# Performance work log

Hardware: AMD Instinct MI355X
Metric: run time of the kernel (lower is better)

## Reference

```python
import jax, jax.numpy as jnp
from jax import lax

D_MODEL = 1024
BATCH = 2
SEQ = 8192
DEPTH = 4
DEC_BATCH = 32
DEC_SEQ = 16
PAST_LEN = 1024

CHUNK = 64
Q_BLOCK = 128
N_MIXERS = 3
N_LAYERS_A = (DEPTH + 2) // 3
N_LAYERS_B = (DEPTH + 1) // 3
N_LAYERS_C = DEPTH // 3
EPS = 1e-6
MLA_HEADS = 16
MLA_Q_LORA = 512
MLA_KV_LORA = 256
MLA_NOPE = 64
MLA_ROPE = 32
MLA_V = 64
ROPE_BASE = 10000.0
MLA_SCALE = (MLA_NOPE + MLA_ROPE) ** -0.5
CMLP_CHUNK = 128
CMLP_WIDTH = 2048
CMLP_GROUPS = 8
DSA_HEADS = 16
DSA_HEAD_DIM = 64
DSA_SCALE = DSA_HEAD_DIM ** -0.5
IDX_HEADS = 8
IDX_DIM = 64
IDX_SCALE = IDX_DIM ** -0.5
TOPK_MAX = 256
D_FF = -(-8 * D_MODEL // (3 * 256)) * 256


def rmsnorm(x, g):
    xf = x.astype(jnp.float32)
    y = xf * lax.rsqrt(jnp.mean(xf * xf, axis=-1, keepdims=True) + EPS)
    return (y * g.astype(jnp.float32)).astype(x.dtype)


def layernorm(x, g, b):
    xf = x.astype(jnp.float32)
    mu = jnp.mean(xf, axis=-1, keepdims=True)
    xc = xf - mu
    y = xc * lax.rsqrt(jnp.mean(xc * xc, axis=-1, keepdims=True) + EPS)
    return (y * g.astype(jnp.float32) + b.astype(jnp.float32)).astype(x.dtype)


def rope(x, pos):
    half = x.shape[-1] // 2
    inv = ROPE_BASE ** (-jnp.arange(half, dtype=jnp.float32) / half)
    ang = pos.astype(jnp.float32)[:, None] * inv[None, :]
    ang = ang.reshape(ang.shape[:1] + (1,) * (x.ndim - 3) + (half,))
    cos, sin = jnp.cos(ang), jnp.sin(ang)
    x1, x2 = x[..., :half].astype(jnp.float32), x[..., half:].astype(jnp.float32)
    return jnp.concatenate([x1 * cos - x2 * sin, x1 * sin + x2 * cos], axis=-1).astype(x.dtype)


def chunk_mask(q_pos, k_pos):
    return (k_pos[None, :] // CHUNK) <= (q_pos[:, None] // CHUNK)


def to_blocks(a):
    b, s = a.shape[:2]
    return jnp.moveaxis(a.reshape((b, s // Q_BLOCK, Q_BLOCK) + a.shape[2:]), 1, 0)


def from_blocks(a):
    a = jnp.moveaxis(a, 0, 1)
    return a.reshape((a.shape[0], a.shape[1] * a.shape[2]) + a.shape[3:])


def swiglu(h, w_in, w_out):
    gu = h @ w_in
    return (jax.nn.silu(gu[..., :D_FF]) * gu[..., D_FF:]) @ w_out


def mla_project(h, pos, w_dq, g_q, w_uq, w_dkv, g_kv, w_ukv):
    c_q = rmsnorm(h @ w_dq, g_q)
    q = jnp.einsum('bsc,chd->bshd', c_q, w_uq)
    q_rope = rope(q[..., MLA_NOPE:], pos)
    q_lat = jnp.einsum('bshn,chn->bshc', q[..., :MLA_NOPE], w_ukv[..., :MLA_NOPE])
    kv = h @ w_dkv
    c_kv = rmsnorm(kv[..., :MLA_KV_LORA], g_kv)
    k_rope = rope(kv[..., MLA_KV_LORA:], pos)
    return q_lat, q_rope, c_kv, k_rope


def mla_attend(q_lat, q_rope, c_kv, k_rope, mask):
    s = (jnp.einsum('bqhc,bkc->bhqk', q_lat, c_kv)
         + jnp.einsum('bqhr,bkr->bhqk', q_rope, k_rope)).astype(jnp.float32) * MLA_SCALE
    p = jax.nn.softmax(jnp.where(mask, s, -jnp.inf), axis=-1).astype(c_kv.dtype)
    return jnp.einsum('bhqk,bkc->bqhc', p, c_kv)


def mla_output(out_lat, w_ukv, w_o):
    v = jnp.einsum('bqhc,chv->bqhv', out_lat, w_ukv[..., MLA_NOPE:])
    return v.reshape(v.shape[:2] + (MLA_HEADS * MLA_V,)) @ w_o


def mla_prompt(h, pos, w_dq, g_q, w_uq, w_dkv, g_kv, w_ukv, w_o):
    q_lat, q_rope, c_kv, k_rope = mla_project(h, pos, w_dq, g_q, w_uq, w_dkv, g_kv, w_ukv)
    nb = h.shape[1] // Q_BLOCK

    def blk(args):
        ql, qr, b0 = args
        q_pos = b0 * Q_BLOCK + jnp.arange(Q_BLOCK)
        return mla_attend(ql, qr, c_kv, k_rope, chunk_mask(q_pos, pos))

    out_lat = from_blocks(lax.map(blk, (to_blocks(q_lat), to_blocks(q_rope), jnp.arange(nb))))
    return mla_output(out_lat, w_ukv, w_o), c_kv, k_rope


def mla_sample(h, pos, c_cache, kr_cache, w_dq, g_q, w_uq, w_dkv, g_kv, w_ukv, w_o):
    q_lat, q_rope, c_new, kr_new = mla_project(h, pos, w_dq, g_q, w_uq, w_dkv, g_kv, w_ukv)
    c_all = jnp.concatenate([c_cache, c_new], axis=1)
    kr_all = jnp.concatenate([kr_cache, kr_new], axis=1)
    mask = jnp.ones((h.shape[1], c_all.shape[1]), dtype=bool)
    out_lat = mla_attend(q_lat, q_rope, c_all, kr_all, mask)
    return mla_output(out_lat, w_ukv, w_o), c_new, kr_new


def chunk_mlp_mix(h, w_in, ln_g, ln_b, w_s, b_s, w_out):
    b, s, _ = h.shape
    n = min(s, CMLP_CHUNK)
    uv = jax.nn.gelu(h @ w_in, approximate=False)
    u = uv[..., :CMLP_WIDTH]
    v = layernorm(uv[..., CMLP_WIDTH:], ln_g, ln_b)
    vg = v.reshape(b, s // n, n, CMLP_GROUPS, CMLP_WIDTH // CMLP_GROUPS)
    w = jnp.tril(w_s[:, :n, :n])
    mixed = jnp.einsum('gts,bcsgd->bctgd', w, vg) + b_s[:, :n].T[:, :, None]
    return (u * mixed.reshape(b, s, CMLP_WIDTH)) @ w_out, v


def dsa_project(h, w_qkv, w_qidx, w_kidx, g_kidx, w_widx):
    b, s, _ = h.shape
    qkv = (h @ w_qkv).reshape(b, s, 3, DSA_HEADS, DSA_HEAD_DIM)
    q_idx = (h @ w_qidx).reshape(b, s, IDX_HEADS, IDX_DIM)
    k_idx = rmsnorm(h @ w_kidx, g_kidx)
    w_idx = (h @ w_widx) * (IDX_HEADS ** -0.5)
    return qkv[:, :, 0], qkv[:, :, 1], qkv[:, :, 2], q_idx, k_idx, w_idx


def dsa_attend(q, q_idx, w_idx, k, v, k_idx, mask, topk):
    logits = jnp.einsum('bqhd,bld->bqhl', q_idx, k_idx).astype(jnp.float32) * IDX_SCALE
    score = jnp.einsum('bqh,bqhl->bql', w_idx.astype(jnp.float32), jax.nn.relu(logits))
    score = jnp.where(mask, score, -jnp.inf)
    sel_score, idx = lax.top_k(score, topk)
    valid = jnp.isfinite(sel_score)
    gather = jax.vmap(lambda kb, ib: kb[ib])
    k_sel, v_sel = gather(k, idx), gather(v, idx)
    s = jnp.einsum('bqhd,bqkhd->bhqk', q, k_sel).astype(jnp.float32) * DSA_SCALE
    p = jax.nn.softmax(jnp.where(valid[:, None], s, -jnp.inf), axis=-1).astype(v.dtype)
    return jnp.einsum('bhqk,bqkhd->bqhd', p, v_sel)


def dsa_output(out, w_o):
    return out.reshape(out.shape[:2] + (DSA_HEADS * DSA_HEAD_DIM,)) @ w_o


def dsa_prompt(h, pos, w_qkv, w_o, w_qidx, w_kidx, g_kidx, w_widx):
    q, k, v, q_idx, k_idx, w_idx = dsa_project(h, w_qkv, w_qidx, w_kidx, g_kidx, w_widx)
    seq = h.shape[1]
    topk = min(TOPK_MAX, seq // 4)

    def blk(args):
        qb, qib, wib, b0 = args
        q_pos = b0 * Q_BLOCK + jnp.arange(Q_BLOCK)
        return dsa_attend(qb, qib, wib, k, v, k_idx, chunk_mask(q_pos, pos), topk)

    out = from_blocks(lax.map(blk, (to_blocks(q), to_blocks(q_idx), to_blocks(w_idx),
                                    jnp.arange(seq // Q_BLOCK))))
    return dsa_output(out, w_o), k, v, k_idx


def dsa_sample(h, k_cache, v_cache, kidx_cache, w_qkv, w_o, w_qidx, w_kidx, g_kidx, w_widx):
    q, k_new, v_new, q_idx, kidx_new, w_idx = dsa_project(h, w_qkv, w_qidx, w_kidx, g_kidx, w_widx)
    k_all = jnp.concatenate([k_cache, k_new], axis=1)
    v_all = jnp.concatenate([v_cache, v_new], axis=1)
    kidx_all = jnp.concatenate([kidx_cache, kidx_new], axis=1)
    n_keys = k_all.shape[1]
    mask = jnp.ones((h.shape[1], n_keys), dtype=bool)
    out = dsa_attend(q, q_idx, w_idx, k_all, v_all, kidx_all, mask, min(TOPK_MAX, n_keys // 4))
    return dsa_output(out, w_o), k_new, v_new, kidx_new


def setup_inputs(seed: int = 0) -> dict:
    key = jax.random.key(seed)
    ks = iter(jax.random.split(key, 64))

    def nrm(shape, scale=1.0):
        return jax.random.normal(next(ks), shape, jnp.float32) * scale

    def gain(shape):
        return 1.0 + 0.05 * nrm(shape)

    NA, NB, NC, D = N_LAYERS_A, N_LAYERS_B, N_LAYERS_C, D_MODEL
    return {
        'x_prompt': nrm((BATCH, SEQ, D)),
        'x_sample': nrm((DEC_BATCH, DEC_SEQ, D)),
        'cache_mla_ckv': nrm((NA, DEC_BATCH, PAST_LEN, MLA_KV_LORA)),
        'cache_mla_krope': nrm((NA, DEC_BATCH, PAST_LEN, MLA_ROPE)),
        'cache_dsa_k': nrm((NC, DEC_BATCH, PAST_LEN, DSA_HEADS, DSA_HEAD_DIM)),
        'cache_dsa_v': nrm((NC, DEC_BATCH, PAST_LEN, DSA_HEADS, DSA_HEAD_DIM)),
        'cache_dsa_kidx': nrm((NC, DEC_BATCH, PAST_LEN, IDX_DIM)),
        'norm_mix': gain((DEPTH, D)),
        'norm_ffn': gain((DEPTH, D)),
        'norm_final': gain((D,)),
        'mla_w_dq': nrm((NA, D, MLA_Q_LORA), D ** -0.5),
        'mla_g_q': gain((NA, MLA_Q_LORA)),
        'mla_w_uq': nrm((NA, MLA_Q_LORA, MLA_HEADS, MLA_NOPE + MLA_ROPE), MLA_Q_LORA ** -0.5),
        'mla_w_dkv': nrm((NA, D, MLA_KV_LORA + MLA_ROPE), D ** -0.5),
        'mla_g_kv': gain((NA, MLA_KV_LORA)),
        'mla_w_ukv': nrm((NA, MLA_KV_LORA, MLA_HEADS, MLA_NOPE + MLA_V), MLA_KV_LORA ** -0.5),
        'mla_w_o': nrm((NA, MLA_HEADS * MLA_V, D), (MLA_HEADS * MLA_V) ** -0.5),
        'cmlp_w_in': nrm((NB, D, 2 * CMLP_WIDTH), D ** -0.5),
        'cmlp_ln_g': gain((NB, CMLP_WIDTH)),
        'cmlp_ln_b': nrm((NB, CMLP_WIDTH), 0.02),
        'cmlp_w_s': nrm((NB, CMLP_GROUPS, CMLP_CHUNK, CMLP_CHUNK), CMLP_CHUNK ** -0.5),
        'cmlp_b_s': gain((NB, CMLP_GROUPS, CMLP_CHUNK)),
        'cmlp_w_out': nrm((NB, CMLP_WIDTH, D), CMLP_WIDTH ** -0.5),
        'dsa_w_qkv': nrm((NC, D, 3 * DSA_HEADS * DSA_HEAD_DIM), D ** -0.5),
        'dsa_w_o': nrm((NC, DSA_HEADS * DSA_HEAD_DIM, D), (DSA_HEADS * DSA_HEAD_DIM) ** -0.5),
        'dsa_w_qidx': nrm((NC, D, IDX_HEADS * IDX_DIM), D ** -0.5),
        'dsa_w_kidx': nrm((NC, D, IDX_DIM), D ** -0.5),
        'dsa_g_kidx': gain((NC, IDX_DIM)),
        'dsa_w_widx': nrm((NC, D, IDX_HEADS), D ** -0.5),
        'ffn_w_in': nrm((DEPTH, D, 2 * D_FF), D ** -0.5),
        'ffn_w_out': nrm((DEPTH, D_FF, D), D_FF ** -0.5),
    }


def reference(x_prompt, x_sample, cache_mla_ckv, cache_mla_krope, cache_dsa_k, cache_dsa_v, cache_dsa_kidx,
              norm_mix, norm_ffn, norm_final,
# ... rest of the reference not shown
```

## Files before the change

### kernel.hip

```cpp
#include <hip/hip_runtime.h>
#include <hip/hip_cooperative_groups.h>
#include <cstdio>
#include <cstring>
#include <cmath>
namespace cg = cooperative_groups;

typedef unsigned short bf16_t;
using bf16x8 = __attribute__((ext_vector_type(8))) short;
using f32x16 = __attribute__((ext_vector_type(16))) float;
using f32x2v = __attribute__((ext_vector_type(2))) float;
using bf2v = __attribute__((ext_vector_type(2))) __bf16;
#define DI __device__ __forceinline__
#define MFMA32(a, b, c) __builtin_amdgcn_mfma_f32_32x32x16_bf16((a), (b), (c), 0, 0, 0)

constexpr int TP = 16384, TS = 512, T = TP + TS;
constexpr int NT = 512;
constexpr int SPAD = 1088, NKS = 1040;
constexpr int KROWS = TP + 32 * SPAD;
constexpr int DFF = 2816;
constexpr float LOG2E = 1.4426950408889634f;
constexpr float EPS = 1e-6f;

constexpr size_t OFF_X = 0;
constexpr size_t OFF_H = OFF_X + (size_t)T * 1024 * 4;
// ... 39 lines not shown
constexpr size_t W_TRIL = W_FF + 4 * WF_SZ;
static_assert(W_TRIL + 131072 == W_ELEMS, "w");

constexpr size_t O_YP = 0;
constexpr size_t O_YS = O_YP + (size_t)TP * 1024;
constexpr size_t O_CKVP = O_YS + (size_t)TS * 1024;
constexpr size_t O_KRP = O_CKVP + (size_t)2 * TP * 256;
constexpr size_t O_CKVS = O_KRP + (size_t)2 * TP * 32;
constexpr size_t O_KRS = O_CKVS + (size_t)2 * TS * 256;
constexpr size_t O_CVS = O_KRS + (size_t)2 * TS * 32;
constexpr size_t O_DKP = O_CVS + (size_t)TS * 2048;
constexpr size_t O_DVP = O_DKP + (size_t)TP * 1024;
constexpr size_t O_DIP = O_DVP + (size_t)TP * 1024;
constexpr size_t O_DKS = O_DIP + (size_t)TP * 64;
constexpr size_t O_DVS = O_DKS + (size_t)TS * 1024;
constexpr size_t O_DIS = O_DVS + (size_t)TS * 1024;
constexpr size_t O_END = O_DIS + (size_t)TS * 64;

constexpr int NJOBS = 25;
struct Job { const float* src; bf16_t* dst; int nsrc, k, ndst, mode, tile0, pad; };
struct Params {
  const float* in[31];
  float* out;
  unsigned char* ws;
  Job jobs[NJOBS];
  int total_tiles, ph_lo, ph_hi, pad;
  double inv_freq[16];
};

#define CAS __attribute__((address_space(4)))
typedef const CAS Params CParams;
#define PREF const CAS Params&
DI unsigned pack2(float a, float b) { f32x2v v = {a, b}; bf2v r = __builtin_convertvector(v, bf2v); return __builtin_bit_cast(unsigned, r); }
DI bf16_t tobf(float a) { return (bf16_t)(pack2(a, 0.f) & 0xffffu); }
DI float frombf(bf16_t v) { return __uint_as_float(((unsigned)v) << 16); }
DI float bflo(unsigned u) { return __uint_as_float(u << 16); }
DI float bfhi(unsigned u) { return __uint_as_float(u & 0xffff0000u); }
DI float shflx(float v, int m, int lane) { return __int_as_float(__builtin_amdgcn_ds_bpermute((lane ^ m) << 2, __float_as_int(v))); }
DI float wave_sum(float v, int lane) {
#pragma unroll
  for (int o = 32; o >= 1; o >>= 1) v += shflx(v, o, lane);
  return v;
}
DI int ltid(int wv) { unsigned m1 = ~0u; asm volatile("" : "+s"(m1)); int t = (wv << 6) | (int)__builtin_amdgcn_mbcnt_hi(m1, __builtin_amdgcn_mbcnt_lo(m1, 0u)); asm volatile("" : "+v"(t)); return t; }
DI int crow(int i, int h) { return (i & 3) + 8 * (i >> 2) + 4 * h; }
DI int rowmap(int t) { if (t < TP) return t; int u = t - TP; return TP + (u >> 4) * SPAD + 1024 + (u & 15); }
DI int tokpos(int t) { return t < TP ? (t & 8191) : 1024 + ((t - TP) & 15); }

DI void transpose_tile(const float* __restrict__ src, int src_ld, int ncols, bf16_t* __restrict__ dst, int dst_ld,
                       int n0, int k0, int mode, float* sm, int tid, bool active) {
  const int nl = (tid & 15) * 4, kq = tid >> 4;
  const int n = n0 + nl;
  int c;
  if (mode == 0) c = n < ncols ? n : -1;
  else { int tt = n >> 5, r = n & 31; int f = tt * 16 + (r & 15); c = (r < 16) ? f : DFF + f; }
  if (active) {
    float4 v[4];
#pragma unroll
    for (int i = 0; i < 4; ++i) {
      int kk = kq + 16 * i;
      v[i] = (c >= 0) ? *(const float4*)(src + (size_t)(k0 + kk) * src_ld + c) : make_float4(0.f, 0.f, 0.f, 0.f);
    }
#pragma unroll
    for (int i = 0; i < 4; ++i) {
      int kk = kq + 16 * i;
      float* d = sm + kk * 65 + nl;
      d[0] = v[i].x; d[1] = v[i].y; d[2] = v[i].z; d[3] = v[i].w;
    }
  }
  __syncthreads();
  if (active) {
    const int kp = (tid & 31) * 2, nr = tid >> 5;
#pragma unroll 4
    for (int i = 0; i < 8; ++i) {
      int nn = nr + 8 * i;
      float a = sm[kp * 65 + nn], b = sm[(kp + 1) * 65 + nn];
      *(unsigned*)(dst + (size_t)(n0 + nn) * dst_ld + k0 + kp) = pack2(a, b);
    }
  }
  __syncthreads();
}

enum { E_F32 = 0, E_RESID, E_SWIGLU, E_GELU, E_MLAQ, E_MLAKV, E_DSA };
struct EArgs {
  float* f0; float* f1; float* f2; float* f3; float* f4; float* f5; float* f6;
  bf16_t* b0; bf16_t* b1; bf16_t* b2; bf16_t* b3;
  const float* rope;
};
using f32x4v = __attribute__((ext_vector_type(4))) float;
#define LAS __attribute__((address_space(3)))
constexpr int G_HT = 128 * 64;
DI int lds_byte(int r, int c) {
  int st = (r >> 4) * 2 + (c >> 5), rr = r & 15, cc = c & 31, ob = rr * 64 + cc * 2;
  return st * 1024 + (ob ^ (((ob >> 9) & 1) << 5));
}
DI void stage_rc(int b, int& R, int& C) {
  int st = b >> 10, sb = b & 1023, swz = sb ^ (((sb >> 9) & 1) << 5);
  R = (st >> 1) * 16 + (swz >> 6); C = (st & 1) * 32 + ((swz & 63) >> 1);
}

template <int EPI, bool ATOM>
DI void epi16(const EArgs& ea, int row0, int gb, int fr, const f32x4v& v0, const f32x4v& v1) {
  if constexpr (EPI == E_F32) {
#pragma unroll
    for (int j = 0; j < 4; ++j) { float* o = ea.f0 + (size_t)(row0 + j) * 1024 + gb + fr; o[0] = v0[j]; o[16] = v1[j]; }
  } else if constexpr (EPI == E_RESID) {
#pragma unroll
    for (int j = 0; j < 4; ++j) { float* o = ea.f0 + (size_t)(row0 + j) * 1024 + gb + fr;
      if constexpr (ATOM) { unsafeAtomicAdd(o, v0[j]); unsafeAtomicAdd(o + 16, v1[j]); } else { o[0] += v0[j]; o[16] += v1[j]; } }
  } else if constexpr (EPI == E_SWIGLU) {
    const int f = (gb >> 1) + fr;
#pragma unroll
    for (int j = 0; j < 4; ++j) { float g = v0[j], u = v1[j]; ea.b0[(size_t)(row0 + j) * DFF + f] = tobf(g / (1.f + __expf(-g)) * u); }
  } else if constexpr (EPI == E_GELU) {
    bf16_t* dstp = (gb < 2048) ? (ea.b0 + gb + fr) : (ea.b1 + (gb - 2048) + fr);
#pragma unroll
    for (int j = 0; j < 4; ++j) {
      float x = v0[j], y = v1[j];
      dstp[(size_t)(row0 + j) * 2048] = tobf(0.5f * x * (1.f + erff(x * 0.70710678118654752f)));
      dstp[(size_t)(row0 + j) * 2048 + 16] = tobf(0.5f * y * (1.f + erff(y * 0.70710678118654752f)));
    }
  } else if constexpr (EPI == E_MLAQ) {
    const float qs = 0.10206207261596577f * LOG2E;
    const bool is_rope = (gb % 96) == 64;
#pragma unroll
    for (int j = 0; j < 4; ++j) {
      const int row = row0 + j;
      float o0 = v0[j], o1 = v1[j];
      if (is_rope) {
        float2 cs = *(const float2*)(ea.rope + ((size_t)tokpos(row) * 16 + fr) * 2);
        o0 = v0[j] * cs.x - v1[j] * cs.y; o1 = v0[j] * cs.y + v1[j] * cs.x;
      }
      bf16_t* o = ea.b0 + (size_t)row * 1536 + gb + fr;
      o[0] = tobf(o0 * qs); o[16] = tobf(o1 * qs);
    }
  } else if constexpr (EPI == E_MLAKV) {
    const int head = gb >> 7, c0 = gb & 127;
    if (c0 < 64) {
#pragma unroll
      for (int j = 0; j < 4; ++j) { bf16_t* o = ea.b0 + (size_t)(row0 + j) * 1024 + head * 64 + c0 + fr; o[0] = tobf(v0[j]); o[16] = tobf(v1[j]); }
    } else {
      const int d = c0 - 64 + fr;
      size_t off;
      if (row0 < TP) { int b = row0 >> 13, s = row0 & 8191; off = ((size_t)((b * 16 + head) * 64 + d)) * 8192 + s;
        uint2 pk; pk.x = pack2(v0[0], v0[1]); pk.y = pack2(v0[2], v0[3]); *(uint2*)(ea.b1 + off) = pk;
        pk.x = pack2(v1[0], v1[1]); pk.y = pack2(v1[2], v1[3]); *(uint2*)(ea.b1 + off + (size_t)16 * 8192) = pk;
      } else { int u = row0 - TP; int b = u / SPAD, s = u - b * SPAD; off = (size_t)TP * 1024 + ((size_t)((b * 16 + head) * 64 + d)) * SPAD + s;
        uint2 pk; pk.x = pack2(v0[0], v0[1]); pk.y = pack2(v0[2], v0[3]); *(uint2*)(ea.b1 + off) = pk;
        pk.x = pack2(v1[0], v1[1]); pk.y = pack2(v1[2], v1[3]); *(uint2*)(ea.b1 + off + (size_t)16 * SPAD) = pk;
      }
    }
  } else if constexpr (EPI == E_DSA) {
    if (gb < 1024) {
      const float qs = 0.125f * LOG2E;
#pragma unroll
      for (int j = 0; j < 4; ++j) { bf16_t* o = ea.b0 + (size_t)(row0 + j) * 1024 + gb + fr; o[0] = tobf(v0[j] * qs); o[16] = tobf(v1[j] * qs); }
    } else if (gb < 2048) {
      const int c = gb - 1024 + fr;
#pragma unroll
      for (int j = 0; j < 4; ++j) {
        const int row = row0 + j;
        float* o = (row < TP) ? ea.f0 + (size_t)row * 1024 + c : ea.f1 + (size_t)(row - TP) * 1024 + c;
        o[0] = v0[j]; o[16] = v1[j];
        bf16_t* ob = ea.b1 + (size_t)rowmap(row) * 1024 + c;
        ob[0] = tobf(v0[j]); ob[16] = tobf(v1[j]);
      }
    } else if (gb < 3072) {
      const int c = gb - 2048 + fr, head = c >> 6, d = c & 63;
#pragma unroll
      for (int j = 0; j < 4; ++j) {
        const int row = row0 + j;
        float* o = (row < TP) ? ea.f2 + (size_t)row * 1024 + c : ea.f3 + (size_t)(row - TP) * 1024 + c;
        o[0] = v0[j]; o[16] = v1[j];
      }
      size_t off, dstr;
      if (row0 < TP) { int b = row0 >> 13, s = row0 & 8191; off = ((size_t)((b * 16 + head) * 64 + d)) * 8192 + s; dstr = 8192; }
      else { int u = row0 - TP; int b = u >> 4, s = 1024 + (u & 15); off = (size_t)TP * 1024 + ((size_t)((b * 16 + head) * 64 + d)) * SPAD + s; dstr = SPAD; }
      uint2 pk; pk.x = pack2(v0[0], v0[1]); pk.y = pack2(v0[2], v0[3]); *(uint2*)(ea.b2 + off) = pk;
      pk.x = pack2(v1[0], v1[1]); pk.y = pack2(v1[2], v1[3]); *(uint2*)(ea.b2 + off + 16 * dstr) = pk;
    } else if (gb < 3584) {
      const int c = gb - 3072 + fr;
#pragma unroll
      for (int j = 0; j < 4; ++j) { bf16_t* o = ea.b3 + (size_t)(row0 + j) * 512 + c; o[0] = tobf(v0[j] * 0.125f); o[16] = tobf(v1[j] * 0.125f); }
    } else if (gb < 3648) {
      const int c = gb - 3584 + fr;
#pragma unroll
      for (int j = 0; j < 4; ++j) { float* o = ea.f4 + (size_t)(row0 + j) * 64 + c; o[0] = v0[j]; o[16] = v1[j]; }
    } else if (gb == 3648) {
      if (fr < 8) {
#pragma unroll
        for (int j = 0; j < 4; ++j) ea.f5[(size_t)(row0 + j) * 8 + fr] = v0[j] * 0.35355339059327379f;
      }
    }
  }
}

template <int EPI, bool ATOM>
DI void gemm256_tile(const bf16_t* __restrict__ A, const bf16_t* __restrict__ Bt, const int K, const int kt0, const int nt, const int brow, const int bcol,
                     const EArgs& ea, unsigned char* smem, int wv) {
  bf16_t* shm = (bf16_t*)smem;
  const int tid = ltid(wv);
#define SA(b, h) (shm + ((b) * 2 + (h)) * G_HT)
#define SB(b, h) (shm + (4 + (b) * 2 + (h)) * G_HT)
#define STAGE(P, BASE, br, kt) do { const char* _gb = (const char*)((BASE) + (long)(br) * K + (long)((kt) + kt0) * 64); \
    __builtin_amdgcn_global_load_lds((const unsigned*)(_gb + voff0), (LAS unsigned*)((char*)(P) + tid * 16), 16, 0, 0); \
    __builtin_amdgcn_global_load_lds((const unsigned*)(_gb + voff1), (LAS unsigned*)((char*)(P) + tid * 16 + 8192), 16, 0, 0); } while (0)
#define LDA(dst, b, h) _Pragma("unroll") for (int m = 0; m < 4; ++m) _Pragma("unroll") for (int k = 0; k < 2; ++k) \
    dst[m][k] = *reinterpret_cast<const bf16x8*>((char*)SA(b, h) + lds_byte(wr * 64 + m * 16 + fr, k * 32 + fq * 8))
#define LDB(dst, b, h) _Pragma("unroll") for (int n = 0; n < 2; ++n) _Pragma("unroll") for (int k = 0; k < 2; ++k) \
    dst[n][k] = *reinterpret_cast<const bf16x8*>((char*)SB(b, h) + lds_byte(wc * 32 + n * 16 + fr, k * 32 + fq * 8))
#define MMA(ai, bj, At_, Bt_) do { __builtin_amdgcn_s_setprio(1); \
    _Pragma("unroll") for (int m = 0; m < 4; ++m) _Pragma("unroll") for (int n = 0; n < 2; ++n) _Pragma("unroll") for (int k = 0; k < 2; ++k) \
      acc[ai][bj][m][n] = __builtin_amdgcn_mfma_f32_16x16x32_bf16(At_[m][k], Bt_[n][k], acc[ai][bj][m][n], 0, 0, 0); \
    __builtin_amdgcn_s_setprio(0); } while (0)
#define WAIT_V(n) asm volatile("s_waitcnt vmcnt(" #n ")" ::: "memory")
#define WAIT_L(n) asm volatile("s_waitcnt lgkmcnt(" #n ")" ::: "memory")
#define BAR __builtin_amdgcn_s_barrier()
#define SCHED __builtin_amdgcn_sched_barrier(0)
  const int wid = tid >> 6, lane = tid & 63, wr = wid >> 2, wc = wid & 3, fr = lane & 15, fq = lane >> 4;
  unsigned voff0, voff1;
  { int r_, c_; stage_rc(tid * 16, r_, c_); voff0 = (unsigned)(r_ * K + c_) * 2u; stage_rc(tid * 16 + 8192, r_, c_); voff1 = (unsigned)(r_ * K + c_) * 2u; }
  f32x4v acc[2][2][4][2];
#pragma unroll
  for (int a = 0; a < 2; ++a)
#pragma unroll
    for (int b = 0; b < 2; ++b)
#pragma unroll
      for (int m = 0; m < 4; ++m)
#pragma unroll
        for (int n = 0; n < 2; ++n) acc[a][b][m][n] = (f32x4v){0.f, 0.f, 0.f, 0.f};
  bf16x8 At[4][2], B0[2][2], B1[2][2];
  const int HALF = 128;
  WAIT_V(0); WAIT_L(0); BAR;
  STAGE(SB(0, 0), Bt, bcol, 0); STAGE(SA(0, 0), A, brow, 0);
  STAGE(SB(0, 1), Bt, bcol + HALF, 0); STAGE(SA(0, 1), A, brow + HALF, 0);
  if (wr == 1) BAR;
  WAIT_V(4); BAR;
  STAGE(SB(1, 0), Bt, bcol, 1); STAGE(SA(1, 0), A, brow, 1); STAGE(SB(1, 1), Bt, bcol + HALF, 1);
  WAIT_V(6); BAR;
  for (int t = 0; t < nt - 2; t += 2) {
    LDB(B0, 0, 0); SCHED; LDA(At, 0, 0); STAGE(SA(1, 1), A, brow + HALF, t + 1);
    WAIT_L(8); BAR; WAIT_L(0); MMA(0, 0, At, B0); BAR; SCHED;
    LDB(B1, 0, 1); STAGE(SB(0, 0), Bt, bcol, t + 2);
    BAR; WAIT_L(0); MMA(0, 1, At, B1); BAR;
// ... 450 lines not shown
        int qt = 31 - (u >> 5), bh = u & 31, b = bh >> 4, h = bh & 15;
        int q0 = b * 8192 + qt * 256;
        attn8_unit<64, false, true>(Q + (size_t)q0 * 1024 + h * 64, 1024, 256,
                                    KK + (size_t)(b * 8192) * 1024 + h * 64, 1024, nullptr,
                                    VT + (size_t)((b * 16 + h) * 64) * 8192, 8192, 8192,
                                    2 * qt + 2, 4 * qt + 1 + (w >> 1), 1 << 30, BM + (size_t)q0 * 256,
                                    AO + (size_t)q0 * 1024 + h * 64, smem, wv);
      } else {
        int v = u - 1024, b = v >> 4, h = v & 15;
        int q0 = TP + b * 16;
        attn8_unit<64, false, true>(Q + (size_t)q0 * 1024 + h * 64, 1024, 16,
                                    KK + (size_t)(TP + b * SPAD) * 1024 + h * 64, 1024, nullptr,
                                    VT + (size_t)TP * 1024 + (size_t)((b * 16 + h) * 64) * SPAD, SPAD, SPAD,
                                    9, (w == 0) ? 17 : 0, NKS, BM + (size_t)q0 * 256,
                                    AO + (size_t)q0 * 1024 + h * 64, smem, wv);
      }
    }
  }
}

constexpr int CAP = 128;
DI int score_bin(float s) {
  unsigned u = __float_as_uint(s);
  int e = (int)((u & 0x7fffffffu) >> 19);
  int m = min(max(e, 1840), 2095) - 1840;
  return (u >> 31) ? (255 - m) : (256 + m);
}

DI void idx_unit(const bf16_t* __restrict__ QI, const float* __restrict__ WI, int q_row0, int nq,
                 const bf16_t* __restrict__ KI, int L, unsigned* __restrict__ BM, unsigned char* smem, int wv) {
  const int tid = ltid(wv), lane = tid & 63, w = tid >> 6, lr = lane & 31, lh = lane >> 5;
  bf16_t* Qs = (bf16_t*)smem;
  float* Ws = (float*)(smem + 36864);
  unsigned* hist = (unsigned*)(smem + 36864 + 1024);
  float* cand_s = (float*)hist;
  int* cand_i = (int*)(smem + 36864 + 1024 + 16384);
  int* bstar = (int*)(smem + 36864 + 1024 + 32768);
  int* need = bstar + 32;
  int* ncand = need + 32;
  __syncthreads();
#pragma unroll
  for (int i = 0; i < 4; ++i) {
    int v = tid + i * NT;
    int hd = v >> 8, q = (v >> 3) & 31, c = (v & 7) * 8;
    int qq = q < nq ? q : 0;
    *(uint4*)(Qs + (hd * 32 + q) * 72 + c) = *(const uint4*)(QI + (size_t)(q_row0 + qq) * 512 + hd * 64 + c);
  }
  if (tid < 256) { int hd = tid >> 5, q = tid & 31; int qq = q < nq ? q : 0; Ws[hd * 32 + q] = WI[(size_t)(q_row0 + qq) * 8 + hd]; }
  for (int i = tid; i < 32 * 256; i += NT) hist[i] = 0u;
  if (tid < 32) { bstar[tid] = -1; need[tid] = 0; ncand[tid] = 0; }
  __syncthreads();
  const int ntile = (L + 255) >> 8;
  const bool do_select = L > 256;
  for (int pass = do_select ? 0 : 1; pass < 2; ++pass) {
    for (int kt = 0; kt < ntile; ++kt) {
      const int key0 = kt * 256 + w * 32;
      if (key0 < L) {
        const int key = key0 + lr;
        bf16x8 kf[4];
#pragma unroll
        for (int s = 0; s < 4; ++s) kf[s] = *(const bf16x8*)(KI + (size_t)key * 64 + s * 16 + lh * 8);
        float sc[16];
#pragma unroll
        for (int i = 0; i < 16; ++i) sc[i] = 0.f;
#pragma unroll 1
        for (int hd = 0; hd < 8; ++hd) {
          f32x16 acc;
#pragma unroll
          for (int i = 0; i < 16; ++i) acc[i] = 0.f;
#pragma unroll
          for (int s = 0; s < 4; ++s) {
            bf16x8 qf = *(const bf16x8*)(Qs + (hd * 32 + lr) * 72 + s * 16 + lh * 8);
            acc = MFMA32(qf, kf[s], acc);
          }
#pragma unroll
          for (int g = 0; g < 4; ++g) {
            float4 wv = *(const float4*)(Ws + hd * 32 + 8 * g + 4 * lh);
            sc[4 * g + 0] += wv.x * fmaxf(acc[4 * g + 0], 0.f);
            sc[4 * g + 1] += wv.y * fmaxf(acc[4 * g + 1], 0.f);
            sc[4 * g + 2] += wv.z * fmaxf(acc[4 * g + 2], 0.f);
            sc[4 * g + 3] += wv.w * fmaxf(acc[4 * g + 3], 0.f);
          }
        }
        const bool kvalid = key < L;
        if (pass == 0) {
#pragma unroll
          for (int i = 0; i < 16; ++i) {
            int q = crow(i, lh);
            if (kvalid) { int b = score_bin(sc[i]); atomicAdd(&hist[q * 256 + (b >> 1)], (b & 1) ? 65536u : 1u); }
          }
        } else {
#pragma unroll
          for (int i = 0; i < 16; ++i) {
            int q = crow(i, lh);
            int b = score_bin(sc[i]);
            int bs = bstar[q];
            bool sel = kvalid && (b > bs);
            bool cnd = kvalid && (b == bs);
            unsigned long long bal = __ballot(sel);
            if (lr == 0 && q < nq) BM[(size_t)(q_row0 + q) * 256 + (key0 >> 5)] = (unsigned)(bal >> (32 * lh));
            if (cnd) {
              int pos = atomicAdd(&ncand[q], 1);
              if (pos < CAP) { cand_s[q * CAP + pos] = sc[i]; cand_i[q * CAP + pos] = key; }
            }
          }
        }
      }
    }
    __syncthreads();
    if (pass == 0) {
      for (int qi = 0; qi < 4; ++qi) {
        const int q = w * 4 + qi;
        unsigned hw[4];
#pragma unroll
        for (int k = 0; k < 4; ++k) hw[k] = hist[q * 256 + 255 - 4 * lane - k];
        int cnt = 0;
#pragma unroll
        for (int k = 0; k < 4; ++k) cnt += (int)(hw[k] >> 16) + (int)(hw[k] & 0xffffu);
        int pre = cnt;
#pragma unroll
        for (int o = 1; o < 64; o <<= 1) { int t = __builtin_amdgcn_ds_bpermute(((lane - o) & 63) << 2, pre); if (lane >= o) pre += t; }
        unsigned long long bal = __ballot(pre >= 256);
        if (bal != 0ull) {
          int fl = __ffsll((long long)bal) - 1;
          if (lane == fl) {
            int running = pre - cnt;
            int bsel = -1, above = 0;
#pragma unroll
            for (int k = 0; k < 4; ++k) {
              int chi = (int)(hw[k] >> 16), clo = (int)(hw[k] & 0xffffu);
              if (bsel < 0) { if (running + chi >= 256) { bsel = 511 - 8 * lane - 2 * k; above = running; } else running += chi; }
              if (bsel < 0) { if (running + clo >= 256) { bsel = 510 - 8 * lane - 2 * k; above = running; } else running += clo; }
            }
            bstar[q] = bsel; need[q] = 256 - above;
          }
        }
      }
      __syncthreads();
    }
  }
  __threadfence();
  __syncthreads();
  if (do_select) {
    for (int pi = tid; pi < 32 * CAP; pi += NT) {
      int q = pi / CAP, c = pi - q * CAP;
      int n = min(ncand[q], CAP);
      if (c < n && q < nq) {
        float sv = cand_s[q * CAP + c]; int iv = cand_i[q * CAP + c];
        int rank = 0;
        for (int j = 0; j < n; ++j) {
          float sj = cand_s[q * CAP + j]; int ij = cand_i[q * CAP + j];
          rank += (sj > sv || (sj == sv && ij < iv)) ? 1 : 0;
        }
        if (rank < need[q]) atomicOr(&BM[(size_t)(q_row0 + q) * 256 + (iv >> 5)], 1u << (iv & 31));
      }
    }
// ... 242 lines not shown
        attn_phase<false>(p, smem, bid, nblk, wv);
      PHASE_END
      PHASE_BEGIN(6)
        EArgs ea{}; ea.f0 = X;
        gemm_phase<E_RESID>((const bf16_t*)(R + D_AO), Wb + W_DS + WD_O, T, 1024, 1024, ea, smem, 0, bid, nblk, wv);
      PHASE_END
    }
    PHASE_BEGIN(1)
      rmsnorm_rows(X, p.in[8] + L * 1024, H, nullptr, nullptr, bid, nblk, wv);
    PHASE_END
    PHASE_BEGIN(15)
      EArgs ea{}; ea.b0 = (bf16_t*)(R + 0);
      gemm_phase<E_SWIGLU>(H, Wb + W_FF + (size_t)L * WF_SZ + WF_IN, T, 2 * DFF, 1024, ea, smem, 0, bid, nblk, wv);
    PHASE_END
    PHASE_BEGIN(6)
      EArgs ea{}; ea.f0 = X;
      gemm_phase<E_RESID>((const bf16_t*)(R + 0), Wb + W_FF + (size_t)L * WF_SZ + WF_OUT, T, 1024, DFF, ea, smem, 0, bid, nblk, wv);
    PHASE_END
  }
  PHASE_BEGIN(1)
    rmsnorm_rows(X, p.in[9], nullptr, p.out + O_YP, p.out + O_YS, bid, nblk, wv);
  PHASE_END
}

extern "C" void kernel_launch(void* const* d_in, const int* in_sizes, int n_in,
                              void* d_out, int out_size, void* d_ws, size_t ws_size,
                              hipStream_t stream) {
  constexpr int kLds = 128 * 1024 + 64;
  static int grid_blocks = 0;
  if (!grid_blocks) {
    int dev = 0, cus = 0, per_cu = 0;
    (void)hipGetDevice(&dev);
    (void)hipDeviceGetAttribute(&cus, hipDeviceAttributeMultiprocessorCount, dev);
    (void)hipFuncSetAttribute((const void*)mega, hipFuncAttributeMaxDynamicSharedMemorySize, kLds);
    (void)hipOccupancyMaxActiveBlocksPerMultiprocessor(&per_cu, (const void*)mega, NT, kLds);
    if (per_cu < 1) per_cu = 1;
    if (per_cu > 1) per_cu = 1;
    grid_blocks = cus * per_cu;
    fprintf(stderr, "grid %d (cus %d per_cu %d) ws %zu need %zu out %d need %zu\n", grid_blocks, cus, per_cu, ws_size, (size_t)WS_NEED, out_size, (size_t)O_END);
  }
  if (ws_size < WS_NEED || n_in != 31 || (size_t)out_size != O_END) { fprintf(stderr, "kernel_launch: bad sizes\n"); return; }
  Params p;
  memset(&p, 0, sizeof(p));
  for (int i = 0; i < 31; ++i) p.in[i] = (const float*)d_in[i];
  p.out = (float*)d_out; p.ws = (unsigned char*)d_ws;
  bf16_t* Wb = (bf16_t*)((unsigned char*)d_ws + OFF_W);
  int nj = 0, tiles = 0;
  auto add = [&](const float* src, int nsrc, int k, bf16_t* dst, int ndst, int mode) {
    Job& jb = p.jobs[nj++]; jb.src = src; jb.dst = dst; jb.nsrc = nsrc; jb.k = k; jb.ndst = ndst; jb.mode = mode; jb.tile0 = tiles; jb.pad = 0;
    tiles += (ndst / 64) * (k / 64);
  };
  for (int j = 0; j < 2; ++j) {
    bf16_t* Wm = Wb + W_MLA + (size_t)j * WM_SZ;
    add(p.in[10] + (size_t)j * 1024 * 512, 512, 1024, Wm + WM_D, 512, 0);
    add(p.in[13] + (size_t)j * 1024 * 288, 288, 1024, Wb + W_MLA + (size_t)j * WM_SZ + WM_D + (size_t)512 * 1024, 512, 0);
    add(p.in[12] + (size_t)j * 512 * 1536, 1536, 512, Wb + W_MLA + (size_t)j * WM_SZ + WM_UQ, 1536, 0);
    add(p.in[15] + (size_t)j * 256 * 2048, 2048, 256, Wb + W_MLA + (size_t)j * WM_SZ + WM_UKV, 2048, 0);
    add(p.in[16] + (size_t)j * 1024 * 1024, 1024, 1024, Wb + W_MLA + (size_t)j * WM_SZ + WM_O, 1024, 0);
  }
  add(p.in[17], 4096, 1024, Wb + W_CM + WC_IN, 4096, 0);
  add(p.in[22], 1024, 2048, Wb + W_CM + WC_OUT, 1024, 0);
  add(p.in[23], 3072, 1024, Wb + W_DS + WD_P, 3072, 0);
  add(p.in[25], 512, 1024, Wb + W_DS + WD_P + (size_t)3072 * 1024, 512, 0);
  add(p.in[26], 64, 1024, Wb + W_DS + WD_P + (size_t)3584 * 1024, 64, 0);
  add(p.in[28], 8, 1024, Wb + W_DS + WD_P + (size_t)3648 * 1024, 192, 0);
  add(p.in[24], 1024, 1024, Wb + W_DS + WD_O, 1024, 0);
  for (int i = 0; i < 4; ++i) {
    add(p.in[29] + (size_t)i * 1024 * 5632, 5632, 1024, Wb + W_FF + (size_t)i * WF_SZ + WF_IN, 5632, 1);
    add(p.in[30] + (size_t)i * 2816 * 1024, 1024, 2816, Wb + W_FF + (size_t)i * WF_SZ + WF_OUT, 1024, 0);
  }
  p.total_tiles = tiles;
  for (int i = 0; i < 16; ++i) p.inv_freq[i] = pow(10000.0, -(double)i / 16.0);
  p.ph_lo = 0; p.ph_hi = 1000;
  (void)hipMemsetAsync((unsigned char*)d_ws + OFF_BAR, 0, 16384, stream);
  void* args[] = {&p};
  hipError_t e = hipLaunchCooperativeKernel((const void*)mega, dim3(grid_blocks), dim3(NT), args, kLds, stream);
  if (e != hipSuccess) fprintf(stderr, "coop launch failed: %s\n", hipGetErrorString(e));
}
```

Baseline: 5.191 ms.

## Interleave weight columns so GEMM epilogues store adjacent pairs; batch DSA candidate appends

A new weight-transpose mode interleaves the output columns of each 32-column group, so every lane's two MFMA accumulator values now belong to adjacent columns. Most epilogues then write one float2 or packed bf16 pair instead of two scattered scalars. Separately, the DSA indexer top-k loop prefetches the next key tile into registers, caches the threshold bins in registers, and replaces per-lane atomic candidate appends with ballot and popcount batched atomics. The aim is fewer and wider global stores and fewer LDS atomics, at the cost of more register pressure and more complex index mapping.

Result: no change. 5.179 ms (-0.2%).

```diff
diff --git a/kernel.hip b/kernel.hip
--- a/kernel.hip
+++ b/kernel.hip
@@ -115,8 +115,11 @@
   const int nl = (tid & 15) * 4, kq = tid >> 4;
   const int n = n0 + nl;
   int c;
-  if (mode == 0) c = n < ncols ? n : -1;
+  if (mode != 1) c = n < ncols ? n : -1;
   else { int tt = n >> 5, r = n & 31; int f = tt * 16 + (r & 15); c = (r < 16) ? f : DFF + f; }
+  int dr[4];
+#pragma unroll
+  for (int e = 0; e < 4; ++e) { int col = nl + e; dr[e] = (mode == 2) ? ((col & 32) + (col & 1) * 16 + ((col & 31) >> 1)) : col; }
   if (active) {
     float4 v[4];
 #pragma unroll
@@ -127,8 +130,8 @@
 #pragma unroll
     for (int i = 0; i < 4; ++i) {
       int kk = kq + 16 * i;
-      float* d = sm + kk * 65 + nl;
-      d[0] = v[i].x; d[1] = v[i].y; d[2] = v[i].z; d[3] = v[i].w;
+      float* d = sm + kk * 65;
+      d[dr[0]] = v[i].x; d[dr[1]] = v[i].y; d[dr[2]] = v[i].z; d[dr[3]] = v[i].w;
     }
   }
   __syncthreads();
@@ -166,22 +169,22 @@
 DI void epi16(const EArgs& ea, int row0, int gb, int fr, const f32x4v& v0, const f32x4v& v1) {
   if constexpr (EPI == E_F32) {
 #pragma unroll
-    for (int j = 0; j < 4; ++j) { float* o = ea.f0 + (size_t)(row0 + j) * 1024 + gb + fr; o[0] = v0[j]; o[16] = v1[j]; }
+    for (int j = 0; j < 4; ++j) *(float2*)(ea.f0 + (size_t)(row0 + j) * 1024 + gb + 2 * fr) = make_float2(v0[j], v1[j]);
   } else if constexpr (EPI == E_RESID) {
 #pragma unroll
-    for (int j = 0; j < 4; ++j) { float* o = ea.f0 + (size_t)(row0 + j) * 1024 + gb + fr;
-      if constexpr (ATOM) { unsafeAtomicAdd(o, v0[j]); unsafeAtomicAdd(o + 16, v1[j]); } else { o[0] += v0[j]; o[16] += v1[j]; } }
+    for (int j = 0; j < 4; ++j) { float* o = ea.f0 + (size_t)(row0 + j) * 1024 + gb + 2 * fr;
+      if constexpr (ATOM) { unsafeAtomicAdd(o, v0[j]); unsafeAtomicAdd(o + 1, v1[j]); }
+      else { float2 x = *(float2*)o; x.x += v0[j]; x.y += v1[j]; *(float2*)o = x; } }
   } else if constexpr (EPI == E_SWIGLU) {
     const int f = (gb >> 1) + fr;
 #pragma unroll
     for (int j = 0; j < 4; ++j) { float g = v0[j], u = v1[j]; ea.b0[(size_t)(row0 + j) * DFF + f] = tobf(g / (1.f + __expf(-g)) * u); }
   } else if constexpr (EPI == E_GELU) {
-    bf16_t* dstp = (gb < 2048) ? (ea.b0 + gb + fr) : (ea.b1 + (gb - 2048) + fr);
+    bf16_t* dstp = (gb < 2048) ? (ea.b0 + gb + 2 * fr) : (ea.b1 + (gb - 2048) + 2 * fr);
 #pragma unroll
     for (int j = 0; j < 4; ++j) {
       float x = v0[j], y = v1[j];
-      dstp[(size_t)(row0 + j) * 2048] = tobf(0.5f * x * (1.f + erff(x * 0.70710678118654752f)));
-      dstp[(size_t)(row0 + j) * 2048 + 16] = tobf(0.5f * y * (1.f + erff(y * 0.70710678118654752f)));
+      *(unsigned*)(dstp + (size_t)(row0 + j) * 2048) = pack2(0.5f * x * (1.f + erff(x * 0.70710678118654752f)), 0.5f * y * (1.f + erff(y * 0.70710678118654752f)));
     }
   } else if constexpr (EPI == E_MLAQ) {
     const float qs = 0.10206207261596577f * LOG2E;
@@ -201,58 +204,54 @@
     const int head = gb >> 7, c0 = gb & 127;
     if (c0 < 64) {
 #pragma unroll
-      for (int j = 0; j < 4; ++j) { bf16_t* o = ea.b0 + (size_t)(row0 + j) * 1024 + head * 64 + c0 + fr; o[0] = tobf(v0[j]); o[16] = tobf(v1[j]); }
+      for (int j = 0; j < 4; ++j) *(unsigned*)(ea.b0 + (size_t)(row0 + j) * 1024 + head * 64 + c0 + 2 * fr) = pack2(v0[j], v1[j]);
     } else {
-      const int d = c0 - 64 + fr;
-      size_t off;
-      if (row0 < TP) { int b = row0 >> 13, s = row0 & 8191; off = ((size_t)((b * 16 + head) * 64 + d)) * 8192 + s;
-        uint2 pk; pk.x = pack2(v0[0], v0[1]); pk.y = pack2(v0[2], v0[3]); *(uint2*)(ea.b1 + off) = pk;
-        pk.x = pack2(v1[0], v1[1]); pk.y = pack2(v1[2], v1[3]); *(uint2*)(ea.b1 + off + (size_t)16 * 8192) = pk;
-      } else { int u = row0 - TP; int b = u / SPAD, s = u - b * SPAD; off = (size_t)TP * 1024 + ((size_t)((b * 16 + head) * 64 + d)) * SPAD + s;
-        uint2 pk; pk.x = pack2(v0[0], v0[1]); pk.y = pack2(v0[2], v0[3]); *(uint2*)(ea.b1 + off) = pk;
-        pk.x = pack2(v1[0], v1[1]); pk.y = pack2(v1[2], v1[3]); *(uint2*)(ea.b1 + off + (size_t)16 * SPAD) = pk;
-      }
+      const int d = c0 - 64 + 2 * fr;
+      size_t off, dstr;
+      if (row0 < TP) { int b = row0 >> 13, s = row0 & 8191; off = ((size_t)((b * 16 + head) * 64 + d)) * 8192 + s; dstr = 8192; }
+      else { int u = row0 - TP; int b = u / SPAD, s = u - b * SPAD; off = (size_t)TP * 1024 + ((size_t)((b * 16 + head) * 64 + d)) * SPAD + s; dstr = SPAD; }
+      uint2 pk; pk.x = pack2(v0[0], v0[1]); pk.y = pack2(v0[2], v0[3]); *(uint2*)(ea.b1 + off) = pk;
+      pk.x = pack2(v1[0], v1[1]); pk.y = pack2(v1[2], v1[3]); *(uint2*)(ea.b1 + off + dstr) = pk;
     }
   } else if constexpr (EPI == E_DSA) {
     if (gb < 1024) {
       const float qs = 0.125f * LOG2E;
 #pragma unroll
-      for (int j = 0; j < 4; ++j) { bf16_t* o = ea.b0 + (size_t)(row0 + j) * 1024 + gb + fr; o[0] = tobf(v0[j] * qs); o[16] = tobf(v1[j] * qs); }
+      for (int j = 0; j < 4; ++j) *(unsigned*)(ea.b0 + (size_t)(row0 + j) * 1024 + gb + 2 * fr) = pack2(v0[j] * qs, v1[j] * qs);
     } else if (gb < 2048) {
-      const int c = gb - 1024 + fr;
+      const int c = gb - 1024 + 2 * fr;
 #pragma unroll
       for (int j = 0; j < 4; ++j) {
         const int row = row0 + j;
         float* o = (row < TP) ? ea.f0 + (size_t)row * 1024 + c : ea.f1 + (size_t)(row - TP) * 1024 + c;
-        o[0] = v0[j]; o[16] = v1[j];
-        bf16_t* ob = ea.b1 + (size_t)rowmap(row) * 1024 + c;
-        ob[0] = tobf(v0[j]); ob[16] = tobf(v1[j]);
+        *(float2*)o = make_float2(v0[j], v1[j]);
+        *(unsigned*)(ea.b1 + (size_t)rowmap(row) * 1024 + c) = pack2(v0[j], v1[j]);
       }
     } else if (gb < 3072) {
-      const int c = gb - 2048 + fr, head = c >> 6, d = c & 63;
+      const int c = gb - 2048 + 2 * fr, head = c >> 6, d = c & 63;
 #pragma unroll
       for (int j = 0; j < 4; ++j) {
         const int row = row0 + j;
         float* o = (row < TP) ? ea.f2 + (size_t)row * 1024 + c : ea.f3 + (size_t)(row - TP) * 1024 + c;
-        o[0] = v0[j]; o[16] = v1[j];
+        *(float2*)o = make_float2(v0[j], v1[j]);
       }
       size_t off, dstr;
       if (row0 < TP) { int b = row0 >> 13, s = row0 & 8191; off = ((size_t)((b * 16 + head) * 64 + d)) * 8192 + s; dstr = 8192; }
       else { int u = row0 - TP; int b = u >> 4, s = 1024 + (u & 15); off = (size_t)TP * 1024 + ((size_t)((b * 16 + head) * 64 + d)) * SPAD + s; dstr = SPAD; }
       uint2 pk; pk.x = pack2(v0[0], v0[1]); pk.y = pack2(v0[2], v0[3]); *(uint2*)(ea.b2 + off) = pk;
-      pk.x = pack2(v1[0], v1[1]); pk.y = pack2(v1[2], v1[3]); *(uint2*)(ea.b2 + off + 16 * dstr) = pk;
+      pk.x = pack2(v1[0], v1[1]); pk.y = pack2(v1[2], v1[3]); *(uint2*)(ea.b2 + off + dstr) = pk;
     } else if (gb < 3584) {
-      const int c = gb - 3072 + fr;
-#pragma unroll
-      for (int j = 0; j < 4; ++j) { bf16_t* o = ea.b3 + (size_t)(row0 + j) * 512 + c; o[0] = tobf(v0[j] * 0.125f); o[16] = tobf(v1[j] * 0.125f); }
+      const int c = gb - 3072 + 2 * fr;
+#pragma unroll
+      for (int j = 0; j < 4; ++j) *(unsigned*)(ea.b3 + (size_t)(row0 + j) * 512 + c) = pack2(v0[j] * 0.125f, v1[j] * 0.125f);
     } else if (gb < 3648) {
-      const int c = gb - 3584 + fr;
-#pragma unroll
-      for (int j = 0; j < 4; ++j) { float* o = ea.f4 + (size_t)(row0 + j) * 64 + c; o[0] = v0[j]; o[16] = v1[j]; }
+      const int c = gb - 3584 + 2 * fr;
+#pragma unroll
+      for (int j = 0; j < 4; ++j) *(float2*)(ea.f4 + (size_t)(row0 + j) * 64 + c) = make_float2(v0[j], v1[j]);
     } else if (gb == 3648) {
-      if (fr < 8) {
-#pragma unroll
-        for (int j = 0; j < 4; ++j) ea.f5[(size_t)(row0 + j) * 8 + fr] = v0[j] * 0.35355339059327379f;
+      if (fr < 4) {
+#pragma unroll
+        for (int j = 0; j < 4; ++j) *(float2*)(ea.f5 + (size_t)(row0 + j) * 8 + 2 * fr) = make_float2(v0[j] * 0.35355339059327379f, v1[j] * 0.35355339059327379f);
       }
     }
   }
@@ -809,14 +808,28 @@
   __syncthreads();
   const int ntile = (L + 255) >> 8;
   const bool do_select = L > 256;
+  int bsr[16];
+  { int m1_ = -1; asm volatile("" : "+v"(m1_));
+#pragma unroll
+    for (int i = 0; i < 16; ++i) bsr[i] = m1_; }
   for (int pass = do_select ? 0 : 1; pass < 2; ++pass) {
+    if (pass == 1) {
+#pragma unroll
+      for (int i = 0; i < 16; ++i) bsr[i] = bstar[crow(i, lh)];
+    }
+    bf16x8 kn0, kn1, kn2, kn3;
+    { const bf16_t* kp = KI + (size_t)(w * 32 + lr) * 64 + lh * 8;
+      kn0 = *(const bf16x8*)(kp); kn1 = *(const bf16x8*)(kp + 16); kn2 = *(const bf16x8*)(kp + 32); kn3 = *(const bf16x8*)(kp + 48); }
     for (int kt = 0; kt < ntile; ++kt) {
       const int key0 = kt * 256 + w * 32;
+      bf16x8 kf[4];
+      kf[0] = kn0; kf[1] = kn1; kf[2] = kn2; kf[3] = kn3;
+      if (key0 + 256 < L) {
+        const bf16_t* kp = KI + (size_t)(key0 + 256 + lr) * 64 + lh * 8;
+        kn0 = *(const bf16x8*)(kp); kn1 = *(const bf16x8*)(kp + 16); kn2 = *(const bf16x8*)(kp + 32); kn3 = *(const bf16x8*)(kp + 48);
+      }
       if (key0 < L) {
         const int key = key0 + lr;
-        bf16x8 kf[4];
-#pragma unroll
-        for (int s = 0; s < 4; ++s) kf[s] = *(const bf16x8*)(KI + (size_t)key * 64 + s * 16 + lh * 8);
         float sc[16];
 #pragma unroll
         for (int i = 0; i < 16; ++i) sc[i] = 0.f;
@@ -847,18 +860,38 @@
             if (kvalid) { int b = score_bin(sc[i]); atomicAdd(&hist[q * 256 + (b >> 1)], (b & 1) ? 65536u : 1u); }
           }
         } else {
+          unsigned myword = 0u, cmask = 0u;
+          unsigned long long any = 0ull;
 #pragma unroll
           for (int i = 0; i < 16; ++i) {
-            int q = crow(i, lh);
-            int b = score_bin(sc[i]);
-            int bs = bstar[q];
-            bool sel = kvalid && (b > bs);
-            bool cnd = kvalid && (b == bs);
-            unsigned long long bal = __ballot(sel);
-            if (lr == 0 && q < nq) BM[(size_t)(q_row0 + q) * 256 + (key0 >> 5)] = (unsigned)(bal >> (32 * lh));
-            if (cnd) {
-              int pos = atomicAdd(&ncand[q], 1);
-              if (pos < CAP) { cand_s[q * CAP + pos] = sc[i]; cand_i[q * CAP + pos] = key; }
+            const int b = score_bin(sc[i]);
+            const int bs = bsr[i];
+            const bool sel = kvalid && (b > bs);
+            const bool cnd = kvalid && (b == bs);
+            const unsigned long long bal = __ballot(sel);
+            myword = (lr == i) ? (unsigned)(bal >> (32 * lh)) : myword;
+            any |= __ballot(cnd);
+            cmask |= cnd ? (1u << i) : 0u;
+          }
+          if (lr < 16 && crow(lr, lh) < nq) BM[(size_t)(q_row0 + crow(lr, lh)) * 256 + (key0 >> 5)] = myword;
+          if (any != 0ull) {
+            int base[16];
+#pragma unroll
+            for (int i = 0; i < 16; ++i) {
+              const unsigned long long cbi = __ballot((cmask >> i) & 1u);
+              base[i] = 0;
+              if (lr == 0) base[i] = atomicAdd(&ncand[crow(i, lh)], __popc((unsigned)(cbi >> (32 * lh))));
+            }
+#pragma unroll
+            for (int i = 0; i < 16; ++i) {
+              const unsigned long long cbi = __ballot((cmask >> i) & 1u);
+              const int bb = __builtin_amdgcn_ds_bpermute((lane & 32) << 2, base[i]);
+              if ((cmask >> i) & 1u) {
+                const unsigned hm = (unsigned)(cbi >> (32 * lh));
+                const int pos = bb + __popc(hm & ((1u << lr) - 1u));
+                const int q = crow(i, lh);
+                if (pos < CAP) { cand_s[q * CAP + pos] = sc[i]; cand_i[q * CAP + pos] = key; }
+              }
             }
           }
         }
@@ -1207,22 +1240,22 @@
   };
   for (int j = 0; j < 2; ++j) {
     bf16_t* Wm = Wb + W_MLA + (size_t)j * WM_SZ;
-    add(p.in[10] + (size_t)j * 1024 * 512, 512, 1024, Wm + WM_D, 512, 0);
-    add(p.in[13] + (size_t)j * 1024 * 288, 288, 1024, Wb + W_MLA + (size_t)j * WM_SZ + WM_D + (size_t)512 * 1024, 512, 0);
+    add(p.in[10] + (size_t)j * 1024 * 512, 512, 1024, Wm + WM_D, 512, 2);
+    add(p.in[13] + (size_t)j * 1024 * 288, 288, 1024, Wb + W_MLA + (size_t)j * WM_SZ + WM_D + (size_t)512 * 1024, 512, 2);
     add(p.in[12] + (size_t)j * 512 * 1536, 1536, 512, Wb + W_MLA + (size_t)j * WM_SZ + WM_UQ, 1536, 0);
-    add(p.in[15] + (size_t)j * 256 * 2048, 2048, 256, Wb + W_MLA + (size_t)j * WM_SZ + WM_UKV, 2048, 0);
-    add(p.in[16] + (size_t)j * 1024 * 1024, 1024, 1024, Wb + W_MLA + (size_t)j * WM_SZ + WM_O, 1024, 0);
-  }
-  add(p.in[17], 4096, 1024, Wb + W_CM + WC_IN, 4096, 0);
-  add(p.in[22], 1024, 2048, Wb + W_CM + WC_OUT, 1024, 0);
-  add(p.in[23], 3072, 1024, Wb + W_DS + WD_P, 3072, 0);
-  add(p.in[25], 512, 1024, Wb + W_DS + WD_P + (size_t)3072 * 1024, 512, 0);
-  add(p.in[26], 64, 1024, Wb + W_DS + WD_P + (size_t)3584 * 1024, 64, 0);
-  add(p.in[28], 8, 1024, Wb + W_DS + WD_P + (size_t)3648 * 1024, 192, 0);
-  add(p.in[24], 1024, 1024, Wb + W_DS + WD_O, 1024, 0);
+    add(p.in[15] + (size_t)j * 256 * 2048, 2048, 256, Wb + W_MLA + (size_t)j * WM_SZ + WM_UKV, 2048, 2);
+    add(p.in[16] + (size_t)j * 1024 * 1024, 1024, 1024, Wb + W_MLA + (size_t)j * WM_SZ + WM_O, 1024, 2);
+  }
+  add(p.in[17], 4096, 1024, Wb + W_CM + WC_IN, 4096, 2);
+  add(p.in[22], 1024, 2048, Wb + W_CM + WC_OUT, 1024, 2);
+  add(p.in[23], 3072, 1024, Wb + W_DS + WD_P, 3072, 2);
+  add(p.in[25], 512, 1024, Wb + W_DS + WD_P + (size_t)3072 * 1024, 512, 2);
+  add(p.in[26], 64, 1024, Wb + W_DS + WD_P + (size_t)3584 * 1024, 64, 2);
+  add(p.in[28], 8, 1024, Wb + W_DS + WD_P + (size_t)3648 * 1024, 192, 2);
+  add(p.in[24], 1024, 1024, Wb + W_DS + WD_O, 1024, 2);
   for (int i = 0; i < 4; ++i) {
     add(p.in[29] + (size_t)i * 1024 * 5632, 5632, 1024, Wb + W_FF + (size_t)i * WF_SZ + WF_IN, 5632, 1);
-    add(p.in[30] + (size_t)i * 2816 * 1024, 1024, 2816, Wb + W_FF + (size_t)i * WF_SZ + WF_OUT, 1024, 0);
+    add(p.in[30] + (size_t)i * 2816 * 1024, 1024, 2816, Wb + W_FF + (size_t)i * WF_SZ + WF_OUT, 1024, 2);
   }
   p.total_tiles = tiles;
   for (int i = 0; i < 16; ++i) p.inv_freq[i] = pow(10000.0, -(double)i / 16.0);
```
